# Optimization experiments

Hardware: AMD Instinct MI355X
Metric: run time of the kernel (lower is better)

Reference implementation:

```python
import math
import jax, jax.numpy as jnp
from jax import lax

D_MODEL = 2048
BATCH = 2
SEQ = 8192
DEPTH = 2

HEAD_DIM = 128
N_MOBA_HEADS = 8
N_FOX_HEADS = 8
MOBA_BLOCK = 256
MOBA_TOPK = 3
MOBA_Q_CHUNK = 64
Q_CHUNK = 128
N_DSA_HEADS = 16
DSA_Q_RANK = 512
DSA_KV_RANK = 512
IDX_HEADS = 16
IDX_DIM = 64
DSA_TOPK_MAX = 256
REL_BUCKETS = 32
REL_MAX_DIST = 128
N_BIAS_HEADS = max(N_MOBA_HEADS, N_DSA_HEADS)
D_FF_DENSE = 5632
N_EXPERTS = 8
MOE_TOPK = 2
D_FF_EXPERT = 7168
EXPERT_ROWS = 256
FORGET_BIAS_CENTER = 2.0
LN_EPS = 1e-5
RMS_EPS = 1e-6
N_EVEN = (DEPTH + 1) // 2
N_ODD = DEPTH // 2
DEEPNORM_ALPHA = (2 * DEPTH) ** 0.25
DEEPNORM_BETA = (8 * DEPTH) ** -0.25
F32 = jnp.float32


def layer_norm(x, g, b):
    xf = x.astype(F32)
    mu = jnp.mean(xf, axis=-1, keepdims=True)
    var = jnp.mean(jnp.square(xf - mu), axis=-1, keepdims=True)
    return ((xf - mu) * lax.rsqrt(var + LN_EPS) * g.astype(F32) + b.astype(F32)).astype(x.dtype)


def rms_norm(x, g):
    xf = x.astype(F32)
    return (xf * lax.rsqrt(jnp.mean(xf * xf, axis=-1, keepdims=True) + RMS_EPS) * g.astype(F32)).astype(x.dtype)


def rel_bucket(dist):
    n = jnp.maximum(dist, 0)
    exact = REL_BUCKETS // 2
    nf = jnp.maximum(n, 1).astype(F32)
    large = exact + (jnp.log(nf / exact) / math.log(REL_MAX_DIST / exact) * (REL_BUCKETS - exact)).astype(jnp.int32)
    large = jnp.minimum(large, REL_BUCKETS - 1)
    return jnp.where(n < exact, n, large)


def rel_bias_per_head(table, bucket):
    n_heads = bucket.shape[1]
    tab = table[:, :n_heads].T.astype(F32)
    hid = jnp.arange(n_heads).reshape((1, n_heads) + (1,) * (bucket.ndim - 2))
    return tab[hid, bucket]


def rel_bias_shared(table, bucket, n_heads):
    return jnp.moveaxis(table[bucket, :n_heads].astype(F32), -1, 0)


def split_heads(z, n_heads):
    b, t, _ = z.shape
    return z.reshape(b, t, n_heads, HEAD_DIM).transpose(0, 2, 1, 3)


def moba_attention(q, k, v, rel_table):
    B, H, T, Dh = q.shape
    nb = -(-T // MOBA_BLOCK)
    tp = nb * MOBA_BLOCK
    pad = ((0, 0), (0, 0), (0, tp - T), (0, 0))
    kp = jnp.pad(k, pad)
    vp = jnp.pad(v, pad)
    kb = kp.reshape(B, H, nb, MOBA_BLOCK, Dh)
    vb = vp.reshape(B, H, nb, MOBA_BLOCK, Dh)
    k_mean = jnp.mean(kb.astype(F32), axis=3)
    n_sel = min(MOBA_TOPK, nb)
    scale = Dh ** -0.5
    blk_ids = jnp.arange(nb)
    offs = jnp.arange(MOBA_BLOCK)
    gather_blocks = jax.vmap(jax.vmap(lambda blocks, idx: blocks[idx]))

    def chunk(ci):
        start = ci * MOBA_Q_CHUNK
        qc = lax.dynamic_slice_in_dim(q, start, MOBA_Q_CHUNK, axis=2)
        t = start + jnp.arange(MOBA_Q_CHUNK)
        own = start // MOBA_BLOCK
        gate = jnp.einsum('bhqd,bhnd->bhqn', qc.astype(F32), k_mean)
        gate = jnp.where(blk_ids < own, gate, -jnp.inf)
        _, sel = lax.top_k(gate, n_sel)
        valid = sel < own
        kg = gather_blocks(kb, sel)
        vg = gather_blocks(vb, sel)
        s_sel = jnp.einsum('bhqd,bhqnld->bhqnl', qc, kg).astype(F32) * scale
        pos = sel[..., None] * MOBA_BLOCK + offs
        s_sel = s_sel + rel_bias_per_head(rel_table, rel_bucket(t[:, None, None] - pos))
        s_sel = jnp.where(valid[..., None], s_sel, -jnp.inf)
        own_start = own * MOBA_BLOCK
        ko = lax.dynamic_slice_in_dim(kp, own_start, MOBA_BLOCK, axis=2)
        vo = lax.dynamic_slice_in_dim(vp, own_start, MOBA_BLOCK, axis=2)
        pos_o = own_start + offs
        s_own = jnp.einsum('bhqd,bhld->bhql', qc, ko).astype(F32) * scale + rel_bias_shared(rel_table, rel_bucket(t[:, None] - pos_o[None, :]), H)
        s_own = jnp.where(pos_o[None, :] <= t[:, None], s_own, -jnp.inf)
        logits = jnp.concatenate([s_sel.reshape(B, H, MOBA_Q_CHUNK, n_sel * MOBA_BLOCK), s_own], axis=-1)
        p = jax.nn.softmax(logits, axis=-1).astype(v.dtype)
        p_sel = p[..., :n_sel * MOBA_BLOCK].reshape(B, H, MOBA_Q_CHUNK, n_sel, MOBA_BLOCK)
        p_own = p[..., n_sel * MOBA_BLOCK:]
        return jnp.einsum('bhqnl,bhqnld->bhqd', p_sel, vg) + jnp.einsum('bhql,bhld->bhqd', p_own, vo)

    outs = lax.map(chunk, jnp.arange(T // MOBA_Q_CHUNK))
    return outs.transpose(1, 0, 3, 2, 4).reshape(B, T, H * Dh)


def forgetting_attention(q, k, v, log_f):
    B, H, T, Dh = q.shape
    csum = jnp.cumsum(log_f, axis=-1)
    scale = Dh ** -0.5
    s_pos = jnp.arange(T)

    def chunk(ci):
        start = ci * Q_CHUNK
        qc = lax.dynamic_slice_in_dim(q, start, Q_CHUNK, axis=2)
        cq = lax.dynamic_slice_in_dim(csum, start, Q_CHUNK, axis=2)
        t = start + jnp.arange(Q_CHUNK)
        s = jnp.einsum('bhqd,bhsd->bhqs', qc, k).astype(F32) * scale + (cq[..., :, None] - csum[:, :, None, :])
        s = jnp.where(s_pos[None, :] <= t[:, None], s, -jnp.inf)
        p = jax.nn.softmax(s, axis=-1).astype(v.dtype)
        return jnp.einsum('bhqs,bhsd->bhqd', p, v)

    outs = lax.map(chunk, jnp.arange(T // Q_CHUNK))
    return outs.transpose(1, 0, 3, 2, 4).reshape(B, T, H * Dh)


def moba_fox_mixer(x, w_in, b_forget, w_out, rel_table):
    wa = N_MOBA_HEADS * HEAD_DIM
    wb = N_FOX_HEADS * HEAD_DIM
    proj = x @ w_in
    cuts = [wa, 2 * wa, 3 * wa, 3 * wa + wb, 3 * wa + 2 * wb, 3 * wa + 3 * wb]
    qa, ka, va, qb, kb, vb, fb = jnp.split(proj, cuts, axis=-1)
    log_f = jax.nn.log_sigmoid(fb.astype(F32) + b_forget.astype(F32)).transpose(0, 2, 1)
    oa = moba_attention(split_heads(qa, N_MOBA_HEADS), split_heads(ka, N_MOBA_HEADS), split_heads(va, N_MOBA_HEADS), rel_table)
    ob = forgetting_attention(split_heads(qb, N_FOX_HEADS), split_heads(kb, N_FOX_HEADS), split_heads(vb, N_FOX_HEADS), log_f)
    return jnp.concatenate([oa, ob], axis=-1) @ w_out


def dsa_mixer(x, w_in, q_norm_g, kv_norm_g, w_uq, w_qidx, w_uk, w_uv, w_out, rel_table):
    B, T, _ = x.shape
    proj = x @ w_in
    c_q, c_kv, k_idx, w_idx = jnp.split(proj, [DSA_Q_RANK, DSA_Q_RANK + DSA_KV_RANK, DSA_Q_RANK + DSA_KV_RANK + IDX_DIM], axis=-1)
    c_q = rms_norm(c_q, q_norm_g)
    c_kv = rms_norm(c_kv, kv_norm_g)
    q_idx = (c_q @ w_qidx).reshape(B, T, IDX_HEADS, IDX_DIM)
    w_idx = w_idx.astype(F32) * IDX_HEADS ** -0.5
    k_sel = min(DSA_TOPK_MAX, T // 4)
    gather_rows = jax.vmap(lambda c, i: c[i])
    s_pos = jnp.arange(T)
    scale = HEAD_DIM ** -0.5

    def chunk(ci):
        start = ci * Q_CHUNK
        t = start + jnp.arange(Q_CHUNK)
        qi = lax.dynamic_slice_in_dim(q_idx, start, Q_CHUNK, axis=1)
        wi = lax.dynamic_slice_in_dim(w_idx, start, Q_CHUNK, axis=1)
        dots = jnp.einsum('bqhd,bsd->bqhs', qi, k_idx).astype(F32) * IDX_DIM ** -0.5
        score = jnp.einsum('bqhs,bqh->bqs', jax.nn.relu(dots), wi)
        score = jnp.where(s_pos[None, None, :] <= t[None, :, None], score, -jnp.inf)
        _, sel = lax.top_k(score, k_sel)
        valid = sel <= t[None, :, None]
        ckv_g = gather_rows(c_kv, sel)
        cq = lax.dynamic_slice_in_dim(c_q, start, Q_CHUNK, axis=1)
        q = (cq @ w_uq).reshape(B, Q_CHUNK, N_DSA_HEADS, HEAD_DIM)
        q_lat = jnp.einsum('bqhd,hrd->bqhr', q, w_uk)
        s = jnp.einsum('bqhr,bqkr->bhqk', q_lat, ckv_g).astype(F32) * scale
        bias = rel_table[rel_bucket(t[None, :, None] - sel), :N_DSA_HEADS].astype(F32)
        s = s + bias.transpose(0, 3, 1, 2)
        s = jnp.where(valid[:, None], s, -jnp.inf)
        p = jax.nn.softmax(s, axis=-1).astype(ckv_g.dtype)
        o_lat = jnp.einsum('bhqk,bqkr->bqhr', p, ckv_g)
        o = jnp.einsum('bqhr,hrd->bqhd', o_lat, w_uv)
        return o.reshape(B, Q_CHUNK, N_DSA_HEADS * HEAD_DIM)

    outs = lax.map(chunk, jnp.arange(T // Q_CHUNK))
    return outs.transpose(1, 0, 2, 3).reshape(B, T, N_DSA_HEADS * HEAD_DIM) @ w_out


def swiglu(x, w1, w3, w2):
    return (jax.nn.silu(x @ w1) * (x @ w3)) @ w2


def moe_swiglu(x, router, w1, w3, w2):
    B, T, D = x.shape
    N = B * T
    xf = x.reshape(N, D)
    logits = (xf @ router).astype(F32)
    top_logits, top_e = lax.top_k(logits, MOE_TOPK)
    gates = jax.nn.softmax(top_logits, axis=-1)
    n_assign = N * MOE_TOPK
    flat_e = top_e.reshape(-1).astype(jnp.int32)
    order = jnp.argsort(flat_e)
    sorted_e = flat_e[order]
    sorted_tok = (order // MOE_TOPK).astype(jnp.int32)
    counts = jnp.bincount(flat_e, length=N_EXPERTS)
    padded = (counts + EXPERT_ROWS - 1) // EXPERT_ROWS * EXPERT_ROWS
    pend = jnp.cumsum(padded)
    pstart = pend - padded
    ustart = jnp.cumsum(counts) - counts
    dest = (pstart[sorted_e] + jnp.arange(n_assign) - ustart[sorted_e]).astype(jnp.int32)
    n_rows = -(-(n_assign + N_EXPERTS * (EXPERT_ROWS - 1)) // EXPERT_ROWS) * EXPERT_ROWS
    n_blk = n_rows // EXPERT_ROWS
    row_tok = jnp.zeros((n_rows,), jnp.int32).at[dest].set(sorted_tok)
    blk_e = jnp.minimum(jnp.searchsorted(pend, jnp.arange(n_blk) * EXPERT_ROWS, side='right'), N_EXPERTS - 1)

    def expert_block(args):
        tok, e = args
        xb = xf[tok]
        h = jax.nn.silu(xb @ w1[e]) * (xb @ w3[e])
        return h @ w2[e]

    rows = lax.map(expert_block, (row_tok.reshape(n_blk, EXPERT_ROWS), blk_e)).reshape(n_rows, D)
    assign_row = jnp.zeros((n_assign,), jnp.int32).at[order].set(dest)
    y = rows[assign_row].reshape(N, MOE_TOPK, D)
    out = jnp.einsum('nkd,nk->nd', y, gates.astype(y.dtype))
    return out.reshape(B, T, D)


def setup_inputs(seed: int = 0) -> dict:
    key = jax.random.key(seed)
    keys = iter(jax.random.split(key, 48))

    def nrm(shape, scale):
# ... rest of the reference not shown
```

## Files before the change

### kernel.hip

```cpp
#include <hip/hip_runtime.h>
#include <cstdint>
#include <cstdio>

#define GAS __attribute__((address_space(1)))
#define LAS __attribute__((address_space(3)))
typedef unsigned short bf16_t;
typedef short bf16x8 __attribute__((ext_vector_type(8)));
typedef short s16x4 __attribute__((ext_vector_type(4)));
typedef float f32x2 __attribute__((ext_vector_type(2)));
typedef float f32x4 __attribute__((ext_vector_type(4)));
typedef float f32x16 __attribute__((ext_vector_type(16)));
typedef unsigned u32x2 __attribute__((ext_vector_type(2)));
typedef unsigned u32x4 __attribute__((ext_vector_type(4)));
typedef GAS unsigned gu32;
#define RLX_AGENT __ATOMIC_RELAXED, __HIP_MEMORY_SCOPE_AGENT
#define LDS_WAIT() asm volatile("s_waitcnt lgkmcnt(0)" ::: "memory")
#define VM_WAIT() asm volatile("s_waitcnt vmcnt(0)" ::: "memory")
#define SBAR() __builtin_amdgcn_sched_barrier(0)

__device__ __forceinline__ unsigned cvt_pk_bf16(float lo, float hi) { unsigned r; asm volatile("v_cvt_pk_bf16_f32 %0, %1, %2" : "=v"(r) : "v"(lo), "v"(hi)); return r; }
__device__ __forceinline__ unsigned f2bf(float f) { unsigned u = __builtin_bit_cast(unsigned, f); return (u + 0x7fffu + ((u >> 16) & 1u)) >> 16; }
__device__ __forceinline__ unsigned pk2(float lo, float hi) { return f2bf(lo) | (f2bf(hi) << 16); }
__device__ __forceinline__ float bf2f(unsigned short b) { return __builtin_bit_cast(float, ((unsigned)b) << 16); }
__device__ __forceinline__ float bflo(unsigned w) { return __builtin_bit_cast(float, w << 16); }
// ... 596 lines not shown
#undef SLOAD_H
#undef SWRITE_HK
#undef SWRITE_HV
#undef SWRITE_H
#undef RESC
#undef KBASE
#undef PREP
#undef HALF_STEP
}
}
constexpr int NWAVES = 8, NTHREADS = 512;
constexpr int BATCH = 2, T = 8192, M = BATCH * T, DM = 2048;
constexpr int NQKV0 = 6144, WIN0_PITCH = 6152, FF0 = 5632, NIN1 = 1104, NIN1P = 1280, NQ1 = 9216, NEXP = 8, FFE = 7168;
constexpr int MAXROWS = 34816;
constexpr float ALPHA = 1.4142135623730951f;
constexpr float LN_EPS = 1e-5f, RMS_EPS = 1e-6f;
constexpr float LOG2E = 1.4426950408889634f;
constexpr size_t MiB = 1u << 20;
constexpr size_t WS_CTL = 0, CTL_ZERO_BYTES = 1 * MiB;
constexpr size_t WS_WIN0 = 2 * MiB, WS_WOUT0 = 26 * MiB, WS_WFF13 = 34 * MiB, WS_WFF2 = 78 * MiB, WS_WIN1 = 100 * MiB, WS_WQ1 = 105 * MiB, WS_WUV = 114 * MiB, WS_WOUT1 = 118 * MiB,
                 WS_WE13 = 126 * MiB, WS_WE2 = 574 * MiB, WS_XB = 798 * MiB, WS_SMALL = 862 * MiB, WS_BIG = 896 * MiB;
constexpr size_t SM_LOGF = WS_SMALL, SM_CL2 = SM_LOGF + (size_t)M * 8 * 4, SM_KMEAN = SM_CL2 + 16 * 8192 * 4, SM_QN = SM_KMEAN + 16 * 32 * 128 * 4, SM_KN = SM_QN + 16 * 32 * 4,
                 SM_WIDX = SM_KN + 16 * 32 * 4 + 3072, SM_KIDX = SM_WIDX + (size_t)M * 16 * 4, SM_RTE = SM_KIDX + (size_t)M * 64 * 2, SM_RTG = SM_RTE + (size_t)M * 2 * 4, SM_RTP = SM_RTG + (size_t)M * 2 * 4,
                 SM_ROW = SM_RTP + (size_t)M * 2 * 4, SM_SEL = SM_ROW + (size_t)M * 2 * 4, SM_STAT = SM_SEL + (size_t)M * 256 * 4, SM_END = SM_STAT + (size_t)M * 2 * 4;
static_assert(SM_END <= WS_BIG, "small region");
constexpr size_t B0_QKV = WS_BIG, B0_O = WS_BIG + 192 * MiB, B0_ACT = WS_BIG + 256 * MiB;
constexpr size_t B1_PROJ = WS_BIG, B1_CQN = WS_BIG + 80 * MiB, B1_CKVN = WS_BIG + 96 * MiB, B1_QIDX = WS_BIG + 112 * MiB, B1_QLAT = WS_BIG + 144 * MiB, B1_SC = WS_BIG + 400 * MiB, B1_OB = WS_BIG;
constexpr size_t SC_PER_BATCH = (size_t)16384 * (64 * 65 / 2);
static_assert(B1_SC + 2 * SC_PER_BATCH * 4 <= WS_BIG + 662 * MiB, "scores");
constexpr size_t B1_XG = WS_BIG, B1_H = WS_BIG + 136 * MiB, B1_Y = WS_BIG;
constexpr size_t B1_SLAB = WS_BIG + 614 * MiB;
constexpr size_t WS_NEED = WS_BIG + 680 * MiB;
constexpr int CW_BAR = 4096, CW_CNT = 8192, CW_QIDX = 12288, CW_QTOPK = 12352, CW_FLAG = 16384;
constexpr int LDS_BYTES = 147456, SCR_BYTES = 143360, MISC_OFF = SCR_BYTES;

struct Args { const float* in[28]; float* out; unsigned char* ws; int ph_lo, ph_hi; };
struct Ctx {
    LAS unsigned char* lds; unsigned char* ldsg; unsigned char* ws; float* out;
    int tid, lane, wave, G, bid;
};

__device__ __forceinline__ void transpose_item(const float* W, int ldw, int Nsrc, int Ndst, bf16_t* WT, int ldt, int koff, int mode, int row_off, int zero_koff, LAS float* scr, int item, int lane) {
    const int nblk = Ndst / 32, kb = item / nblk, nb = item % nblk, k0 = 64 * kb, n0 = 32 * nb;
    const int ncol = n0 + (lane & 31); const bool ok = ncol < Nsrc;
    float tv[32];
#pragma unroll
    for (int i = 0; i < 32; ++i) { const int kk = 2 * i + (lane >> 5); tv[i] = ok ? W[(size_t)(k0 + kk) * ldw + ncol] : 0.f; }
#pragma unroll
    for (int i = 0; i < 32; ++i) { const int kk = 2 * i + (lane >> 5); scr[kk * 33 + (lane & 31)] = tv[i]; }
    LDS_WAIT(); asm volatile("" ::: "memory");
    const int c = lane & 7;
#pragma unroll
    for (int j = 0; j < 4; ++j) { const int n = (lane >> 3) + 8 * j; const LAS float* s = scr + (8 * c) * 33 + n;
        u32x4 o; o.x = pk2(s[0 * 33], s[1 * 33]); o.y = pk2(s[2 * 33], s[3 * 33]); o.z = pk2(s[4 * 33], s[5 * 33]); o.w = pk2(s[6 * 33], s[7 * 33]);
        const int nn = n0 + n; const int drow = mode ? ((nn >> 7) * 256 + row_off + (nn & 127)) : (row_off + nn);
        *(GAS u32x4*)(WT + (size_t)drow * ldt + koff + k0 + 8 * c) = o;
        if (zero_koff >= 0) *(GAS u32x4*)(WT + (size_t)drow * ldt + zero_koff + k0 + 8 * c) = (u32x4){0u, 0u, 0u, 0u}; }
    LDS_WAIT(); asm volatile("" ::: "memory");
}

__device__ __forceinline__ void transpose_item8(const float* W, int ldw, int Ndst, unsigned char* WT, int ldt, int mode, int row_off, LAS float* scr, int item, int lane, int koff = 0, int zero_koff = -1) {
    const int nblk = Ndst / 32, kb = item / nblk, nb = item % nblk, k0 = 64 * kb, n0 = 32 * nb;
    const int ncol = n0 + (lane & 31);
    float tv[32];
#pragma unroll
    for (int i = 0; i < 32; ++i) { const int kk = 2 * i + (lane >> 5); tv[i] = W[(size_t)(k0 + kk) * ldw + ncol]; }
#pragma unroll
    for (int i = 0; i < 32; ++i) { const int kk = 2 * i + (lane >> 5); scr[kk * 33 + (lane & 31)] = tv[i] * 64.0f; }
    LDS_WAIT(); asm volatile("" ::: "memory");
    const int c = lane & 7;
#pragma unroll
    for (int j = 0; j < 4; ++j) { const int n = (lane >> 3) + 8 * j; const LAS float* s = scr + (8 * c) * 33 + n;
        u32x2 o; o.x = pg8::pk4_fp8(s[0 * 33], s[1 * 33], s[2 * 33], s[3 * 33]); o.y = pg8::pk4_fp8(s[4 * 33], s[5 * 33], s[6 * 33], s[7 * 33]);
        const int nn = n0 + n; const int drow = mode ? ((nn >> 7) * 256 + row_off + (nn & 127)) : (row_off + nn);
        *(GAS u32x2*)(WT + (size_t)drow * ldt + koff + k0 + 8 * c) = o;
        if (zero_koff >= 0) *(GAS u32x2*)(WT + (size_t)drow * ldt + zero_koff + k0 + 8 * c) = (u32x2){0u, 0u}; }
    LDS_WAIT(); asm volatile("" ::: "memory");
}
template <bool F8>
__device__ __forceinline__ void transpose_tile(const float* W, int ldw, int Nsrc, void* WTv, int ldt, int koff, int mode, int row_off, int zero_koff, int k0, int n0, LAS float* tile, int tid) {
    constexpr int KT = F8 ? 128 : 64, NI = KT / 8;
    const int wv = tid >> 6, ln = tid & 63;
    float v[NI][4];
#pragma unroll
    for (int i = 0; i < NI; ++i)
#pragma unroll
        for (int e = 0; e < 4; ++e) { const int col = ln + 64 * e; v[i][e] = (n0 + col) < Nsrc ? W[(size_t)(k0 + wv + 8 * i) * ldw + n0 + col] : 0.f; }
#pragma unroll
    for (int i = 0; i < NI; ++i)
#pragma unroll
        for (int e = 0; e < 4; ++e) tile[(wv + 8 * i) * 257 + ln + 64 * e] = v[i][e];
    __syncthreads();
    const int c = tid & 7;
#pragma unroll
    for (int j = 0; j < 4; ++j) { const int n = (tid >> 3) + 64 * j; const int nn = n0 + n; const int drow = mode ? ((nn >> 7) * 256 + row_off + (nn & 127)) : (row_off + nn);
        if constexpr (F8) { const LAS float* s = tile + (16 * c) * 257 + n; u32x4 o;
            o.x = pg8::pk4_fp8(s[0 * 257] * 64.f, s[1 * 257] * 64.f, s[2 * 257] * 64.f, s[3 * 257] * 64.f); o.y = pg8::pk4_fp8(s[4 * 257] * 64.f, s[5 * 257] * 64.f, s[6 * 257] * 64.f, s[7 * 257] * 64.f);
            o.z = pg8::pk4_fp8(s[8 * 257] * 64.f, s[9 * 257] * 64.f, s[10 * 257] * 64.f, s[11 * 257] * 64.f); o.w = pg8::pk4_fp8(s[12 * 257] * 64.f, s[13 * 257] * 64.f, s[14 * 257] * 64.f, s[15 * 257] * 64.f);
            *(GAS u32x4*)((unsigned char*)WTv + (size_t)drow * ldt + koff + k0 + 16 * c) = o; }
        else { const LAS float* s = tile + (8 * c) * 257 + n; u32x4 o;
            o.x = pk2(s[0 * 257], s[1 * 257]); o.y = pk2(s[2 * 257], s[3 * 257]); o.z = pk2(s[4 * 257], s[5 * 257]); o.w = pk2(s[6 * 257], s[7 * 257]);
            *(GAS u32x4*)((bf16_t*)WTv + (size_t)drow * ldt + koff + k0 + 8 * c) = o;
            if (zero_koff >= 0) *(GAS u32x4*)((bf16_t*)WTv + (size_t)drow * ldt + zero_koff + k0 + 8 * c) = (u32x4){0u, 0u, 0u, 0u}; } }
    __syncthreads();
}
struct ProIn { const float *x, *w_in0, *b_forget, *w_out0, *w1, *w3, *w2, *w_in1, *w_uq, *w_qidx, *w_uk, *w_uv, *w_out1, *e1, *e3, *e2; };
__device__ __forceinline__ void phase_prologue(const Ctx& F, const ProIn& I) {
    LAS float* scr = (LAS float*)(F.lds + F.wave * 8448);
    LAS float* wf = (LAS float*)(F.lds + 69632);
    const int gw = F.bid * NWAVES + F.wave, NGW = F.G * NWAVES;
    unsigned char* ws = F.ws;
    for (int i = F.tid; i < 8 * 2048; i += NTHREADS) { const int j = i & 7, k = i >> 3; wf[j * 2048 + k] = I.w_in0[(size_t)k * WIN0_PITCH + 6144 + j]; }
    __syncthreads();
    for (int m = gw; m < M; m += NGW) {
        const GAS f32x4* xr = (const GAS f32x4*)(I.x + (size_t)m * DM) + F.lane;
        f32x4 v[8];
#pragma unroll
        for (int j = 0; j < 8; ++j) v[j] = xr[64 * j];
        GAS u32x2* o8 = (GAS u32x2*)((bf16_t*)(ws + WS_XB) + (size_t)m * DM) + F.lane;
#pragma unroll
        for (int j = 0; j < 8; ++j) { u32x2 w; w.x = pk2(v[j][0], v[j][1]); w.y = pk2(v[j][2], v[j][3]); o8[64 * j] = w; }
        float z = 0.f;
#pragma unroll 1
        for (int h = 0; h < 8; ++h) { float s = 0.f;
#pragma unroll
            for (int j = 0; j < 8; ++j) { const f32x4 w = *(const LAS f32x4*)(wf + h * 2048 + 256 * j + 4 * F.lane); s += v[j][0] * w[0] + v[j][1] * w[1] + v[j][2] * w[2] + v[j][3] * w[3]; }
            s = wave_sum(s); z = (F.lane == h) ? s : z; }
        if (F.lane < 8) {
            z += I.b_forget[F.lane];
            const float lf = z >= 0.f ? -log1pf(expf(-z)) : z - log1pf(expf(z));
            ((float*)(ws + SM_LOGF))[(size_t)m * 8 + F.lane] = lf; }
    }
    __syncthreads();
    {
        LAS float* tile = (LAS float*)F.lds;
        unsigned char* const W_IN0 = ws + WS_WIN0; unsigned char* const W_OUT0 = ws + WS_WOUT0; unsigned char* const W_FF13 = ws + WS_WFF13; unsigned char* const W_FF2 = ws + WS_WFF2;
        unsigned char* const W_IN1 = ws + WS_WIN1; unsigned char* const W_Q1 = ws + WS_WQ1; unsigned char* const W_OUT1 = ws + WS_WOUT1;
        unsigned char* const W_E13 = ws + WS_WE13; unsigned char* const W_E2 = ws + WS_WE2;
        constexpr int T_IN0 = (2048 / 128) * (6144 / 128), T_SQ = (2048 / 128) * (2048 / 128), T_FF = (2048 / 128) * (FF0 / 128), T_FF2 = (FF0 / 128) * (2048 / 128), T_IN1 = (2048 / 128) * (NIN1P / 128),
                      T_QI = (512 / 128) * (1024 / 128), T_E = (2048 / 128) * (FFE / 128), T_E2 = (FFE / 128) * (2048 / 128);
        constexpr int TOT = 8 * (2 * T_E + T_E2) + 2 * T_FF + T_FF2 + T_IN0 + 2 * T_SQ + T_IN1 + T_QI;
#define TILE_DECODE(it_, Wp, ldw_, Nsrc_, Dp, ldt_, f8_, mode_, roff_, k0_, n0_) do { int r = (it_); \
            if (r < 8 * T_E) { const int e = r / T_E, rr = r % T_E, nb = FFE / 128; Wp = I.e1 + (size_t)e * 2048 * FFE; ldw_ = FFE; Nsrc_ = FFE; Dp = W_E13 + (size_t)e * 2 * FFE * 2048; ldt_ = 2048; f8_ = 1; mode_ = 1; roff_ = 0; k0_ = 128 * (rr / nb); n0_ = 128 * (rr % nb); break; } r -= 8 * T_E; \
            if (r < 8 * T_E) { const int e = r / T_E, rr = r % T_E, nb = FFE / 128; Wp = I.e3 + (size_t)e * 2048 * FFE; ldw_ = FFE; Nsrc_ = FFE; Dp = W_E13 + (size_t)e * 2 * FFE * 2048; ldt_ = 2048; f8_ = 1; mode_ = 1; roff_ = 128; k0_ = 128 * (rr / nb); n0_ = 128 * (rr % nb); break; } r -= 8 * T_E; \
            if (r < 8 * T_E2) { const int e = r / T_E2, rr = r % T_E2, nb = 2048 / 128; Wp = I.e2 + (size_t)e * FFE * 2048; ldw_ = 2048; Nsrc_ = 2048; Dp = W_E2 + (size_t)e * 2048 * FFE; ldt_ = FFE; f8_ = 1; mode_ = 0; roff_ = 0; k0_ = 128 * (rr / nb); n0_ = 128 * (rr % nb); break; } r -= 8 * T_E2; \
            if (r < T_FF) { const int nb = FF0 / 128; Wp = I.w1; ldw_ = FF0; Nsrc_ = FF0; Dp = W_FF13; ldt_ = 2048; f8_ = 1; mode_ = 1; roff_ = 0; k0_ = 128 * (r / nb); n0_ = 128 * (r % nb); break; } r -= T_FF; \
            if (r < T_FF) { const int nb = FF0 / 128; Wp = I.w3; ldw_ = FF0; Nsrc_ = FF0; Dp = W_FF13; ldt_ = 2048; f8_ = 1; mode_ = 1; roff_ = 128; k0_ = 128 * (r / nb); n0_ = 128 * (r % nb); break; } r -= T_FF; \
            if (r < T_FF2) { const int nb = 2048 / 128; Wp = I.w2; ldw_ = 2048; Nsrc_ = 2048; Dp = W_FF2; ldt_ = FF0; f8_ = 1; mode_ = 0; roff_ = 0; k0_ = 128 * (r / nb); n0_ = 128 * (r % nb); break; } r -= T_FF2; \
            if (r < T_IN0) { const int nb = 6144 / 128; Wp = I.w_in0; ldw_ = WIN0_PITCH; Nsrc_ = 6144; Dp = W_IN0; ldt_ = 2048; f8_ = 0; mode_ = 0; roff_ = 0; k0_ = 128 * (r / nb); n0_ = 128 * (r % nb); break; } r -= T_IN0; \
            if (r < T_SQ) { const int nb = 2048 / 128; Wp = I.w_out0; ldw_ = 2048; Nsrc_ = 2048; Dp = W_OUT0; ldt_ = 2048; f8_ = 1; mode_ = 0; roff_ = 0; k0_ = 128 * (r / nb); n0_ = 128 * (r % nb); break; } r -= T_SQ; \
            if (r < T_SQ) { const int nb = 2048 / 128; Wp = I.w_out1; ldw_ = 2048; Nsrc_ = 2048; Dp = W_OUT1; ldt_ = 2048; f8_ = 1; mode_ = 0; roff_ = 0; k0_ = 128 * (r / nb); n0_ = 128 * (r % nb); break; } r -= T_SQ; \
            if (r < T_IN1) { const int nb = NIN1P / 128; Wp = I.w_in1; ldw_ = NIN1; Nsrc_ = NIN1; Dp = W_IN1; ldt_ = 2048; f8_ = 0; mode_ = 0; roff_ = 0; k0_ = 128 * (r / nb); n0_ = 128 * (r % nb); break; } r -= T_IN1; \
            { const int nb = 1024 / 128; Wp = I.w_qidx; ldw_ = 1024; Nsrc_ = 1024; Dp = W_Q1; ldt_ = 512; f8_ = 0; mode_ = 0; roff_ = 8192; k0_ = 128 * (r / nb); n0_ = 128 * (r % nb); } } while (0)
        const int wv = F.wave, ln = F.lane, tid = F.tid;
        float v[16][2];
#define TILE_LOAD(it_) do { const float* Wp; unsigned char* Dp; int ldw_, Nsrc_, ldt_, f8_, mode_, roff_, k0_, n0_; TILE_DECODE(it_, Wp, ldw_, Nsrc_, Dp, ldt_, f8_, mode_, roff_, k0_, n0_); (void)Dp; (void)ldt_; (void)f8_; (void)mode_; (void)roff_; \
            _Pragma("unroll") for (int i = 0; i < 16; ++i) _Pragma("unroll") for (int e = 0; e < 2; ++e) { const int col = n0_ + ln + 64 * e; v[i][e] = col < Nsrc_ ? Wp[(size_t)(k0_ + wv + 8 * i) * ldw_ + col] : 0.f; } } while (0)
        int it = F.bid;
        if (it < TOT) {
            TILE_LOAD(it);
#pragma unroll
            for (int i = 0; i < 16; ++i) { tile[(wv + 8 * i) * 129 + ln] = v[i][0]; tile[(wv + 8 * i) * 129 + ln + 64] = v[i][1]; }
            __syncthreads();
            for (;;) {
                const int nx = it + F.G; const bool more = nx < TOT;
                if (more) TILE_LOAD(nx);
                { const float* Wp; unsigned char* Dp; int ldw_, Nsrc_, ldt_, f8_, mode_, roff_, k0_, n0_; TILE_DECODE(it, Wp, ldw_, Nsrc_, Dp, ldt_, f8_, mode_, roff_, k0_, n0_); (void)Wp; (void)ldw_; (void)Nsrc_;
                  if (f8_) { const int c = tid & 7;
#pragma unroll
                      for (int j = 0; j < 2; ++j) { const int n = (tid >> 3) + 64 * j, nn = n0_ + n; const int drow = mode_ ? ((nn >> 7) * 256 + roff_ + (nn & 127)) : (roff_ + nn);
                          const LAS float* s = tile + (16 * c) * 129 + n; u32x4 o;
                          o.x = pg8::pk4_fp8(s[0 * 129] * 64.f, s[1 * 129] * 64.f, s[2 * 129] * 64.f, s[3 * 129] * 64.f); o.y = pg8::pk4_fp8(s[4 * 129] * 64.f, s[5 * 129] * 64.f, s[6 * 129] * 64.f, s[7 * 129] * 64.f);
                          o.z = pg8::pk4_fp8(s[8 * 129] * 64.f, s[9 * 129] * 64.f, s[10 * 129] * 64.f, s[11 * 129] * 64.f); o.w = pg8::pk4_fp8(s[12 * 129] * 64.f, s[13 * 129] * 64.f, s[14 * 129] * 64.f, s[15 * 129] * 64.f);
                          *(GAS u32x4*)(Dp + (size_t)drow * ldt_ + k0_ + 16 * c) = o; } }
                  else { const int c = tid & 15;
#pragma unroll
                      for (int j = 0; j < 4; ++j) { const int n = (tid >> 4) + 32 * j, nn = n0_ + n; const int drow = roff_ + nn;
                          const LAS float* s = tile + (8 * c) * 129 + n; u32x4 o;
                          o.x = pk2(s[0 * 129], s[1 * 129]); o.y = pk2(s[2 * 129], s[3 * 129]); o.z = pk2(s[4 * 129], s[5 * 129]); o.w = pk2(s[6 * 129], s[7 * 129]);
                          *(GAS u32x4*)(Dp + ((size_t)drow * ldt_ + k0_ + 8 * c) * 2) = o; } } }
                if (!more) break;
                __syncthreads();
#pragma unroll
                for (int i = 0; i < 16; ++i) { tile[(wv + 8 * i) * 129 + ln] = v[i][0]; tile[(wv + 8 * i) * 129 + ln + 64] = v[i][1]; }
                __syncthreads();
                it = nx;
            }
        }
        __syncthreads();
#undef TILE_LOAD
#undef TILE_DECODE
        bf16_t* const W_UV = (bf16_t*)(ws + WS_WUV);
        { LAS float* scr = (LAS float*)(F.lds + F.wave * 8448); constexpr int I_UV = (512 / 64) * (128 / 32);
          for (int it = gw; it < 16 * I_UV; it += NGW) { const int h = it / I_UV, rr = it % I_UV;
              transpose_item8(I.w_uv + (size_t)h * 512 * 128, 128, 128, (unsigned char*)W_UV, 1024, 0, h * 128, scr, rr, F.lane, (h & 1) * 512, ((h & 1) ^ 1) * 512); } }
    }
    {
        const float* wuq = I.w_uq; const float* wuk = I.w_uk; bf16_t* WQ = (bf16_t*)(ws + WS_WQ1);
        constexpr float C2s = 0.08838834764831845f * LOG2E;
        const int l15 = F.lane & 15, l4 = F.lane >> 4;
        for (int it = gw; it < 16 * 16 * 16; it += NGW) {
            const int h = it >> 8, rt = (it >> 4) & 15, jt = it & 15;
            f32x4 acc[2][2] = {};
            const float* ap = wuk + ((size_t)h * 512 + rt * 32 + l15) * 128 + 4 * l4;
            const float* bp = wuq + (size_t)(jt * 32 + l15) * 2048 + h * 128 + 4 * l4;
#pragma unroll 2
            for (int J = 0; J < 8; ++J) {
                const f32x4 a0 = *(const f32x4*)(ap + 16 * J), a1 = *(const f32x4*)(ap + 16 * 128 + 16 * J), b0 = *(const f32x4*)(bp + 16 * J), b1 = *(const f32x4*)(bp + (size_t)16 * 2048 + 16 * J);
#pragma unroll
                for (int e = 0; e < 4; ++e) {
                    acc[0][0] = __builtin_amdgcn_mfma_f32_16x16x4f32(a0[e], b0[e], acc[0][0], 0, 0, 0); acc[0][1] = __builtin_amdgcn_mfma_f32_16x16x4f32(a0[e], b1[e], acc[0][1], 0, 0, 0);
                    acc[1][0] = __builtin_amdgcn_mfma_f32_16x16x4f32(a1[e], b0[e], acc[1][0], 0, 0, 0); acc[1][1] = __builtin_amdgcn_mfma_f32_16x16x4f32(a1[e], b1[e], acc[1][1], 0, 0, 0); }
            }
#pragma unroll
            for (int a = 0; a < 2; ++a)
#pragma unroll
                for (int b = 0; b < 2; ++b)
#pragma unroll
                    for (int e = 0; e < 4; ++e) { const int r = rt * 32 + a * 16 + l4 * 4 + e, j = jt * 32 + b * 16 + l15;
                        WQ[(size_t)(h * 512 + r) * 512 + j] = (bf16_t)f2bf(acc[a][b][e] * C2s); }
        }
    }
}

__device__ __forceinline__ void phase_pre0(const Ctx& F) {
    unsigned char* ws = F.ws;
    LAS float* red = (LAS float*)F.lds;
    for (int job = F.bid; job < 16 + 256; job += F.G) {
        if (job < 16) {
            const int b = job >> 3, h = job & 7; const float* lf = (const float*)(ws + SM_LOGF) + (size_t)b * T * 8 + h;
            float v[16]; float s = 0.f;
#pragma unroll
            for (int i = 0; i < 16; ++i) { s += lf[(size_t)(F.tid * 16 + i) * 8]; v[i] = s; }
            float inc = s;
#pragma unroll
            for (int o = 1; o < 64; o <<= 1) { const float t = __shfl_up(inc, o); if (F.lane >= o) inc += t; }
            if (F.lane == 63) red[F.wave] = inc;
            __syncthreads();
            float base = 0.f;
            for (int w = 0; w < F.wave; ++w) base += red[w];
            base += inc - s;
            float* cl = (float*)(ws + SM_CL2) + (size_t)job * 8192 + F.tid * 16;
#pragma unroll
            for (int i = 0; i < 16; ++i) cl[i] = (base + v[i]) * LOG2E;
            __syncthreads();
        } else {
            const int jj = job - 16;
            for (int half = 0; half < 2; ++half) {
                const int bh = jj >> 4, blk = (jj & 15) * 2 + half;
                const bf16_t* kA = (const bf16_t*)(ws + B0_QKV) + ((size_t)(1 * 16 + bh) * 8192 + blk * 256) * 128;
                const bf16_t* qB = (const bf16_t*)(ws + B0_QKV) + ((size_t)(3 * 16 + bh) * 8192 + blk * 256) * 128;
                const bf16_t* kB = (const bf16_t*)(ws + B0_QKV) + ((size_t)(4 * 16 + bh) * 8192 + blk * 256) * 128;
                const int rg = F.tid >> 4, c8 = F.tid & 15;
                float cs[8] = {0, 0, 0, 0, 0, 0, 0, 0}; float qm = 0.f, km = 0.f;
                for (int i = 0; i < 8; ++i) { const int row = rg * 8 + i;
                    const u32x4 a = *(const u32x4*)(kA + (size_t)row * 128 + c8 * 8), q = *(const u32x4*)(qB + (size_t)row * 128 + c8 * 8), k = *(const u32x4*)(kB + (size_t)row * 128 + c8 * 8);
                    float sq = 0.f, sk = 0.f;
#pragma unroll
                    for (int e = 0; e < 4; ++e) { cs[2 * e] += bflo(a[e]); cs[2 * e + 1] += bfhi(a[e]);
                        sq += bflo(q[e]) * bflo(q[e]) + bfhi(q[e]) * bfhi(q[e]); sk += bflo(k[e]) * bflo(k[e]) + bfhi(k[e]) * bfhi(k[e]); }
#pragma unroll
                    for (int o = 1; o < 16; o <<= 1) { sq += __shfl_xor(sq, o); sk += __shfl_xor(sk, o); }
                    qm = fmaxf(qm, sq); km = fmaxf(km, sk); }
#pragma unroll
                for (int e = 0; e < 8; ++e) red[rg * 128 + c8 * 8 + e] = cs[e];
                qm = wave_max(qm); km = wave_max(km);
                if (F.lane == 0) { red[4096 + F.wave] = qm; red[4096 + 8 + F.wave] = km; }
                __syncthreads();
                if (F.tid < 128) { float s = 0.f; for (int g = 0; g < 32; ++g) s += red[g * 128 + F.tid]; ((float*)(ws + SM_KMEAN))[((size_t)bh * 32 + blk) * 128 + F.tid] = s * (1.0f / 256.0f); }
                if (F.tid == 128) { float a = 0.f, k = 0.f; for (int w = 0; w < 8; ++w) { a = fmaxf(a, red[4096 + w]); k = fmaxf(k, red[4096 + 8 + w]); }
                    ((float*)(ws + SM_QN))[bh * 32 + blk] = a; ((float*)(ws + SM_KN))[bh * 32 + blk] = k; }
                __syncthreads();
            }
        }
    }
}

__device__ __forceinline__ int rel_bucket_dev(int n) {
    if (n < 16) return n;
    const int l = 16 + (int)(logf((float)n / 16.0f) / 2.0794415416798357f * 16.0f);
    return l > 31 ? 31 : l;
}

#define ATT_COMMON() \
    unsigned char* ws = F.ws; char* lds = (char*)F.ldsg; \
    const bf16_t* QKV = (const bf16_t*)(ws + B0_QKV); unsigned char* O = ws + B0_O; \
    LAS float* ncl = (LAS float*)(F.lds + att::OFF_NCL); LAS float* lut = (LAS float*)(F.lds + att::OFF_LUT); LAS float* kmL = (LAS float*)(F.lds + att::OFF_KM); LAS int* misc = (LAS int*)(F.lds + att::OFF_MISC); \
    const size_t TSTR = (size_t)16 * 8192 * 128; \
    const int tid0 = F.tid;
#define ATT_LANE() int tid = tid0; asm volatile("" : "+v"(tid)); const int wid = __builtin_amdgcn_readfirstlane(tid >> 6), lane = tid & 63, r32 = lane & 31, hi = lane >> 5;
__device__ __forceinline__ void phase_attn0_moba(const Ctx& F, const float* tab) {
    ATT_COMMON()
    for (int u = F.bid; u < 256; u += F.G) {
        const int bh = u >> 4, b = bh >> 3, h = bh & 7;
        for (int i = tid0; i < 129; i += NTHREADS) lut[i] = tab[rel_bucket_dev(i) * 16 + h] * LOG2E;
        const float farL = tab[31 * 16 + h] * LOG2E;
        for (int pass = 0; pass < 2; ++pass) {
            ATT_LANE()
            const int qb = pass ? 31 - (u & 15) : (u & 15), P0 = qb * 256;
            const bf16_t* Qp = QKV + 0 * TSTR + ((size_t)bh * 8192 + P0) * 128; const bf16_t* Kh = QKV + 1 * TSTR + (size_t)bh * 8192 * 128; const bf16_t* Vh = QKV + 2 * TSTR + (size_t)bh * 8192 * 128;
            for (int i = tid; i < qb * 128; i += NTHREADS) kmL[i] = ((const float*)(ws + SM_KMEAN))[(size_t)bh * 32 * 128 + i];
            bf16x8 qr[8];
#pragma unroll
            for (int d0 = 0; d0 < 8; ++d0) qr[d0] = att::load8(Qp + (size_t)(wid * 32 + r32) * 128 + d0 * 16 + hi * 8);
            __syncthreads();
            float g1 = -__builtin_inff(), g2 = g1, g3 = g1; int i1 = -1, i2 = -1, i3 = -1;
            for (int blk = 0; blk < qb; ++blk) {
                float g = 0.f; const LAS float* km = kmL + blk * 128 + hi * 8;
#pragma unroll
                for (int d0 = 0; d0 < 8; ++d0) { const f32x4 k0 = *(const LAS f32x4*)(km + d0 * 16), k1 = *(const LAS f32x4*)(km + d0 * 16 + 4); const u32x4 q = *reinterpret_cast<const u32x4*>(&qr[d0]);
                    g += bflo(q[0]) * k0[0] + bfhi(q[0]) * k0[1] + bflo(q[1]) * k0[2] + bfhi(q[1]) * k0[3] + bflo(q[2]) * k1[0] + bfhi(q[2]) * k1[1] + bflo(q[3]) * k1[2] + bfhi(q[3]) * k1[3]; }
                g += __shfl_xor(g, 32);
                if (g > g1) { g3 = g2; i3 = i2; g2 = g1; i2 = i1; g1 = g; i1 = blk; }
                else if (g > g2) { g3 = g2; i3 = i2; g2 = g; i2 = blk; }
                else if (g > g3) { g3 = g; i3 = blk; }
            }
            unsigned selmask = 1u << qb;
            if (i1 >= 0) selmask |= 1u << i1; if (i2 >= 0) selmask |= 1u << i2; if (i3 >= 0) selmask |= 1u << i3;
            att::attn_block<1, 2048>(Qp, Kh, Vh, O + ((size_t)b * 8192 + P0) * 2048 + h * 128, P0, 0, (P0 + 255) / 64 + 1, lds, ncl, 0, lut, selmask, farL, qr, tid);
        }
    }
}
__device__ __forceinline__ void phase_attn0_fox(const Ctx& F) {
    ATT_COMMON()
    for (int u = F.bid; u < 512; u += F.G) {
        ATT_LANE()
        const int bh = u >> 5, b = bh >> 3, h = bh & 7, qb = 31 - (u & 31), P0 = qb * 256;
        const float* cl2 = (const float*)(ws + SM_CL2) + (size_t)bh * 8192;
        const bf16_t* Qp = QKV + 3 * TSTR + ((size_t)bh * 8192 + P0) * 128; const bf16_t* Kh = QKV + 4 * TSTR + (size_t)bh * 8192 * 128; const bf16_t* Vh = QKV + 5 * TSTR + (size_t)bh * 8192 * 128;
        const float ref = cl2[P0];
        if (wid == 0) {
            float kmax = 0.f; for (int i = lane; i <= qb; i += 64) kmax = fmaxf(kmax, ((const float*)(ws + SM_KN))[bh * 32 + i]);
            kmax = wave_max(kmax);
            const float qmax = ((const float*)(ws + SM_QN))[bh * 32 + qb];
            const float B2 = (105.0f + 2.0f * sqrtf(qmax * kmax) * att::SCALE * 1.0001f) * LOG2E;
            const int ntile = P0 / 64; int first = ntile;
            for (int base = 0; base < ntile; base += 64) { const int J = base + lane; const bool need = (J < ntile) && (cl2[64 * J + 63] - ref <= B2);
                const unsigned long long bal = __ballot(need); if (bal) { first = base + __builtin_ctzll(bal); break; } }
            if (lane == 0) misc[0] = first;
        }
        bf16x8 qr[8];
#pragma unroll
// ... 677 lines not shown
```

Baseline: 5.119 ms.

## Double-buffer weight transpose-convert tiles with vectorized loads and pre-converted LDS staging

Reworks the weight pre-conversion loop (fp32 to fp8/bf16 transposed tiles). Global reads become 16-byte vector loads of 4x4 sub-blocks. Values are converted to fp8/bf16 before being written to LDS, so the emit stage only copies packed bytes. Two register sets and two LDS buffers let tiles it and it+G be processed per iteration with a single barrier each, which overlaps the next loads with conversion and cuts synchronization. The cost is more registers and LDS, plus an out-of-range column clamp that reads column 0 instead of writing zeros for padded tiles.

```diff
diff --git a/kernel.hip b/kernel.hip
--- a/kernel.hip
+++ b/kernel.hip
@@ -772,42 +772,48 @@
             if (r < T_SQ) { const int nb = 2048 / 128; Wp = I.w_out1; ldw_ = 2048; Nsrc_ = 2048; Dp = W_OUT1; ldt_ = 2048; f8_ = 1; mode_ = 0; roff_ = 0; k0_ = 128 * (r / nb); n0_ = 128 * (r % nb); break; } r -= T_SQ; \
             if (r < T_IN1) { const int nb = NIN1P / 128; Wp = I.w_in1; ldw_ = NIN1; Nsrc_ = NIN1; Dp = W_IN1; ldt_ = 2048; f8_ = 0; mode_ = 0; roff_ = 0; k0_ = 128 * (r / nb); n0_ = 128 * (r % nb); break; } r -= T_IN1; \
             { const int nb = 1024 / 128; Wp = I.w_qidx; ldw_ = 1024; Nsrc_ = 1024; Dp = W_Q1; ldt_ = 512; f8_ = 0; mode_ = 0; roff_ = 8192; k0_ = 128 * (r / nb); n0_ = 128 * (r % nb); } } while (0)
-        const int wv = F.wave, ln = F.lane, tid = F.tid;
-        float v[16][2];
-#define TILE_LOAD(it_) do { const float* Wp; unsigned char* Dp; int ldw_, Nsrc_, ldt_, f8_, mode_, roff_, k0_, n0_; TILE_DECODE(it_, Wp, ldw_, Nsrc_, Dp, ldt_, f8_, mode_, roff_, k0_, n0_); (void)Dp; (void)ldt_; (void)f8_; (void)mode_; (void)roff_; \
-            _Pragma("unroll") for (int i = 0; i < 16; ++i) _Pragma("unroll") for (int e = 0; e < 2; ++e) { const int col = n0_ + ln + 64 * e; v[i][e] = col < Nsrc_ ? Wp[(size_t)(k0_ + wv + 8 * i) * ldw_ + col] : 0.f; } } while (0)
-        int it = F.bid;
-        if (it < TOT) {
-            TILE_LOAD(it);
-#pragma unroll
-            for (int i = 0; i < 16; ++i) { tile[(wv + 8 * i) * 129 + ln] = v[i][0]; tile[(wv + 8 * i) * 129 + ln + 64] = v[i][1]; }
+        const int tid = F.tid;
+        f32x4 va[2][4], vb[2][4];
+        const int nb4 = tid & 31, kbb = tid >> 5;
+        constexpr int T0_F8END = 8 * (2 * T_E + T_E2) + 2 * T_FF + T_FF2;
+#define TILE_F8(it_) ((it_) < T0_F8END || ((it_) >= T0_F8END + T_IN0 && (it_) < T0_F8END + T_IN0 + 2 * T_SQ))
+#define TILE_LOAD(v, it_) do { const float* Wp; unsigned char* Dp; int ldw_, Nsrc_, ldt_, f8_, mode_, roff_, k0_, n0_; TILE_DECODE(it_, Wp, ldw_, Nsrc_, Dp, ldt_, f8_, mode_, roff_, k0_, n0_); (void)Dp; (void)ldt_; (void)f8_; (void)mode_; (void)roff_; \
+            int col = n0_ + 4 * nb4; col = col < Nsrc_ ? col : 0;        \
+            _Pragma("unroll") for (int j = 0; j < 2; ++j) { const float* rp_ = Wp + (size_t)(k0_ + 4 * (kbb + 16 * j)) * ldw_ + col; \
+                _Pragma("unroll") for (int r_ = 0; r_ < 4; ++r_) v[j][r_] = *(const f32x4*)(rp_ + (size_t)r_ * ldw_); } } while (0)
+#define TILE_TO_LDS(v, buf_, it_) do { LAS unsigned char* ob_ = (buf_); \
+            if (TILE_F8(it_)) { _Pragma("unroll") for (int j = 0; j < 2; ++j) _Pragma("unroll") for (int e = 0; e < 4; ++e) \
+                    *(LAS unsigned*)(ob_ + (4 * nb4 + e) * 144 + 4 * (kbb + 16 * j)) = pg8::pk4_fp8(v[j][0][e] * 64.f, v[j][1][e] * 64.f, v[j][2][e] * 64.f, v[j][3][e] * 64.f); } \
+            else { _Pragma("unroll") for (int j = 0; j < 2; ++j) _Pragma("unroll") for (int e = 0; e < 4; ++e) { u32x2 w_; w_.x = pk2(v[j][0][e], v[j][1][e]); w_.y = pk2(v[j][2][e], v[j][3][e]); \
+                    *(LAS u32x2*)(ob_ + (4 * nb4 + e) * 272 + 8 * (kbb + 16 * j)) = w_; } } } while (0)
+#define TILE_EMIT(buf_, it_) do { const float* Wp; unsigned char* Dp; int ldw_, Nsrc_, ldt_, f8_, mode_, roff_, k0_, n0_; TILE_DECODE(it_, Wp, ldw_, Nsrc_, Dp, ldt_, f8_, mode_, roff_, k0_, n0_); (void)Wp; (void)ldw_; (void)Nsrc_; \
+            const LAS unsigned char* ib_ = (buf_); \
+            if (f8_) { const int c = tid & 7;                     \
+                _Pragma("unroll") for (int j = 0; j < 2; ++j) { const int n = (tid >> 3) + 64 * j, nn = n0_ + n; const int drow = mode_ ? ((nn >> 7) * 256 + roff_ + (nn & 127)) : (roff_ + nn); \
+                    *(GAS u32x4*)(Dp + (size_t)drow * ldt_ + k0_ + 16 * c) = *(const LAS u32x4*)(ib_ + n * 144 + 16 * c); } } \
+            else { const int c = tid & 15;                       \
+                _Pragma("unroll") for (int j = 0; j < 4; ++j) { const int n = (tid >> 4) + 32 * j, nn = n0_ + n; const int drow = roff_ + nn; \
+                    *(GAS u32x4*)(Dp + ((size_t)drow * ldt_ + k0_ + 8 * c) * 2) = *(const LAS u32x4*)(ib_ + n * 272 + 16 * c); } } } while (0)
+        LAS unsigned char* const buf0 = F.lds; LAS unsigned char* const buf1 = F.lds + 36864;
+        const int G2 = 2 * F.G;
+        if (F.bid < TOT) TILE_LOAD(va, F.bid);
+        if (F.bid + F.G < TOT) TILE_LOAD(vb, F.bid + F.G);
+        for (int it = F.bid; it < TOT; it += G2) {
+            TILE_TO_LDS(va, buf0, it);
+            if (it + G2 < TOT) TILE_LOAD(va, it + G2);
             __syncthreads();
-            for (;;) {
-                const int nx = it + F.G; const bool more = nx < TOT;
-                if (more) TILE_LOAD(nx);
-                { const float* Wp; unsigned char* Dp; int ldw_, Nsrc_, ldt_, f8_, mode_, roff_, k0_, n0_; TILE_DECODE(it, Wp, ldw_, Nsrc_, Dp, ldt_, f8_, mode_, roff_, k0_, n0_); (void)Wp; (void)ldw_; (void)Nsrc_;
-                  if (f8_) { const int c = tid & 7;
-#pragma unroll
-                      for (int j = 0; j < 2; ++j) { const int n = (tid >> 3) + 64 * j, nn = n0_ + n; const int drow = mode_ ? ((nn >> 7) * 256 + roff_ + (nn & 127)) : (roff_ + nn);
-                          const LAS float* s = tile + (16 * c) * 129 + n; u32x4 o;
-                          o.x = pg8::pk4_fp8(s[0 * 129] * 64.f, s[1 * 129] * 64.f, s[2 * 129] * 64.f, s[3 * 129] * 64.f); o.y = pg8::pk4_fp8(s[4 * 129] * 64.f, s[5 * 129] * 64.f, s[6 * 129] * 64.f, s[7 * 129] * 64.f);
-                          o.z = pg8::pk4_fp8(s[8 * 129] * 64.f, s[9 * 129] * 64.f, s[10 * 129] * 64.f, s[11 * 129] * 64.f); o.w = pg8::pk4_fp8(s[12 * 129] * 64.f, s[13 * 129] * 64.f, s[14 * 129] * 64.f, s[15 * 129] * 64.f);
-                          *(GAS u32x4*)(Dp + (size_t)drow * ldt_ + k0_ + 16 * c) = o; } }
-                  else { const int c = tid & 15;
-#pragma unroll
-                      for (int j = 0; j < 4; ++j) { const int n = (tid >> 4) + 32 * j, nn = n0_ + n; const int drow = roff_ + nn;
-                          const LAS float* s = tile + (8 * c) * 129 + n; u32x4 o;
-                          o.x = pk2(s[0 * 129], s[1 * 129]); o.y = pk2(s[2 * 129], s[3 * 129]); o.z = pk2(s[4 * 129], s[5 * 129]); o.w = pk2(s[6 * 129], s[7 * 129]);
-                          *(GAS u32x4*)(Dp + ((size_t)drow * ldt_ + k0_ + 8 * c) * 2) = o; } } }
-                if (!more) break;
+            TILE_EMIT(buf0, it);
+            if (it + F.G < TOT) {
+                TILE_TO_LDS(vb, buf1, it + F.G);
+                if (it + F.G + G2 < TOT) TILE_LOAD(vb, it + F.G + G2);
                 __syncthreads();
-#pragma unroll
-                for (int i = 0; i < 16; ++i) { tile[(wv + 8 * i) * 129 + ln] = v[i][0]; tile[(wv + 8 * i) * 129 + ln + 64] = v[i][1]; }
-                __syncthreads();
-                it = nx;
+                TILE_EMIT(buf1, it + F.G);
             }
         }
         __syncthreads();
+#undef TILE_TO_LDS
+#undef TILE_EMIT
+#undef TILE_F8
 #undef TILE_LOAD
 #undef TILE_DECODE
         bf16_t* const W_UV = (bf16_t*)(ws + WS_WUV);
```

Measured after the change: 5.117 ms. No clear change (-0.1%).
